# Performance work log

Hardware: AMD Instinct MI355X
Metric: run time of the kernel (lower is better)

## Reference

```python
import jax, jax.numpy as jnp
from jax import lax

D_MODEL = 1024
BATCH = 2
SEQ = 8192
DEPTH = 2

GRID_W = 64
CTX_LEN = 256
HEAD_DIM = 64
N_HEADS_A = 8
N_KV_A = 2
N_HEADS_B = 8
N_HEADS_C = 8
N_KV_C = 2
MIX_WIDTH = HEAD_DIM * (N_HEADS_A + N_HEADS_B + N_HEADS_C)
Q_BLOCK = 128
NB_ROWS = 8
NB_COLS = 16
WINDOW = 128
ROPE_THETA = 10000.0
EPS = 1e-6
IN_SIZES = (
    N_HEADS_A * HEAD_DIM, N_KV_A * HEAD_DIM, N_KV_A * HEAD_DIM,
    N_HEADS_B * HEAD_DIM, N_HEADS_B * HEAD_DIM, N_HEADS_B * HEAD_DIM,
    N_HEADS_C * HEAD_DIM, N_KV_C * HEAD_DIM, N_KV_C * HEAD_DIM,
    MIX_WIDTH,
)
IN_WIDTH = sum(IN_SIZES)


def rmsnorm(x, w):
    xf = x.astype(jnp.float32)
    y = xf * lax.rsqrt(jnp.mean(xf * xf, axis=-1, keepdims=True) + EPS)
    return y.astype(x.dtype) * w


def softmax_f32(s, dtype):
    return jax.nn.softmax(s.astype(jnp.float32), axis=-1).astype(dtype)


def heads(z, h):
    return z.reshape(z.shape[:-1] + (h, HEAD_DIM))


def split_cols(z):
    outs, off = [], 0
    for sz in IN_SIZES:
        outs.append(z[..., off:off + sz])
        off += sz
    return outs


def axial_rope(n, dtype):
    t = jnp.arange(n, dtype=jnp.int32)
    rows = (t // GRID_W).astype(jnp.float32)
    cols = (t % GRID_W).astype(jnp.float32)
    n_freq = HEAD_DIM // 4
    freq = ROPE_THETA ** (-jnp.arange(n_freq, dtype=jnp.float32) / n_freq)
    ang = jnp.concatenate([rows[:, None] * freq, cols[:, None] * freq], axis=-1)
    return jnp.cos(ang).astype(dtype), jnp.sin(ang).astype(dtype)


def apply_rope(x, cos, sin):
    x1, x2 = jnp.split(x, 2, axis=-1)
    c = cos[None, :, None, :]
    s = sin[None, :, None, :]
    return jnp.concatenate([x1 * c - x2 * s, x1 * s + x2 * c], axis=-1)


def global_gqa(q, k, v, qc, kc, vc, cos, sin, qn, kn, need_ctx):
    B, N = q.shape[0], q.shape[1]
    C = qc.shape[1]
    G = N_HEADS_A // N_KV_A
    scale = HEAD_DIM ** -0.5
    q = apply_rope(rmsnorm(heads(q, N_HEADS_A), qn), cos, sin) * scale
    k = apply_rope(rmsnorm(heads(k, N_KV_A), kn), cos, sin)
    v = heads(v, N_KV_A)
    qc = rmsnorm(heads(qc, N_HEADS_A), qn) * scale
    kc = rmsnorm(heads(kc, N_KV_A), kn)
    vc = heads(vc, N_KV_A)
    k_all = jnp.concatenate([k, kc], axis=1)
    v_all = jnp.concatenate([v, vc], axis=1)
    nblk = N // Q_BLOCK
    qb = q.reshape(B, nblk, Q_BLOCK, N_KV_A, G, HEAD_DIM).transpose(1, 0, 2, 3, 4, 5)

    def block(qi):
        s = jnp.einsum('bqhgd,bkhd->bhgqk', qi, k_all)
        p = softmax_f32(s, v_all.dtype)
        return jnp.einsum('bhgqk,bkhd->bqhgd', p, v_all)

    y = lax.map(block, qb).transpose(1, 0, 2, 3, 4, 5).reshape(B, N, N_HEADS_A * HEAD_DIM)
    yc = None
    if need_ctx:
        qcg = qc.reshape(B, C, N_KV_A, G, HEAD_DIM)
        p = softmax_f32(jnp.einsum('bqhgd,bkhd->bhgqk', qcg, kc), vc.dtype)
        yc = jnp.einsum('bhgqk,bkhd->bqhgd', p, vc).reshape(B, C, N_HEADS_A * HEAD_DIM)
    return y, yc


def neighbourhood_attn(q, k, v, qc, kc, vc, rpb, need_ctx):
    B, N = q.shape[0], q.shape[1]
    C = qc.shape[1]
    H = N_HEADS_B
    scale = HEAD_DIM ** -0.5
    rows = N // GRID_W
    kh = min(NB_ROWS, rows)
    kw = NB_COLS
    t = jnp.arange(N, dtype=jnp.int32)
    r = t // GRID_W
    col = t % GRID_W
    rs = jnp.clip(r - kh // 2, 0, rows - kh)
    cs = jnp.clip(col - kw // 2, 0, GRID_W - kw)
    key_r = rs[:, None, None] + jnp.arange(kh, dtype=jnp.int32)[None, :, None]
    key_c = cs[:, None, None] + jnp.arange(kw, dtype=jnp.int32)[None, None, :]
    idx = (key_r * GRID_W + key_c).reshape(N, kh * kw)
    rel = ((key_r - r[:, None, None] + NB_ROWS - 1) * (2 * NB_COLS - 1)
           + (key_c - col[:, None, None] + NB_COLS - 1)).reshape(N, kh * kw)
    rpb_flat = rpb.reshape(H, -1)
    q = heads(q, H) * scale
    k = heads(k, H)
    v = heads(v, H)
    qc = heads(qc, H) * scale
    kc = heads(kc, H)
    vc = heads(vc, H)
    nblk = N // Q_BLOCK
    kn = kh * kw
    xs = (q.reshape(B, nblk, Q_BLOCK, H, HEAD_DIM).transpose(1, 0, 2, 3, 4),
          idx.reshape(nblk, Q_BLOCK, kn), rel.reshape(nblk, Q_BLOCK, kn))

    def block(args):
        qi, ii, ri = args
        kg = jnp.take(k, ii, axis=1)
        vg = jnp.take(v, ii, axis=1)
        s_nb = jnp.einsum('bqhd,bqkhd->bhqk', qi, kg) + jnp.take(rpb_flat, ri, axis=1)[None]
        s_ctx = jnp.einsum('bqhd,bchd->bhqc', qi, kc)
        p = softmax_f32(jnp.concatenate([s_nb, s_ctx], axis=-1), v.dtype)
        return (jnp.einsum('bhqk,bqkhd->bqhd', p[..., :kn], vg)
                + jnp.einsum('bhqc,bchd->bqhd', p[..., kn:], vc))

    y = lax.map(block, xs).transpose(1, 0, 2, 3, 4).reshape(B, N, H * HEAD_DIM)
    yc = None
    if need_ctx:
        p = softmax_f32(jnp.einsum('bqhd,bchd->bhqc', qc, kc), vc.dtype)
        yc = jnp.einsum('bhqc,bchd->bqhd', p, vc).reshape(B, C, H * HEAD_DIM)
    return y, yc


def window_gqa(q, k, v, qc, kc, vc, cos, sin, sink, need_ctx):
    B, N = q.shape[0], q.shape[1]
    C = qc.shape[1]
    G = N_HEADS_C // N_KV_C
    scale = HEAD_DIM ** -0.5
    q = (apply_rope(heads(q, N_HEADS_C), cos, sin) * scale).reshape(B, N, N_KV_C, G, HEAD_DIM)
    k = apply_rope(heads(k, N_KV_C), cos, sin)
    v = heads(v, N_KV_C)
    qc = (heads(qc, N_HEADS_C) * scale).reshape(B, C, N_KV_C, G, HEAD_DIM)
    kc = heads(kc, N_KV_C)
    vc = heads(vc, N_KV_C)
    pad = ((0, 0), (WINDOW, WINDOW), (0, 0), (0, 0))
    kp = jnp.pad(k, pad)
    vp = jnp.pad(v, pad)
    span = Q_BLOCK + 2 * WINDOW
    sink_l = sink.astype(jnp.float32).reshape(N_KV_C, G)
    neg = jnp.finfo(jnp.float32).min
    nblk = N // Q_BLOCK
    qs = q.reshape(B, nblk, Q_BLOCK, N_KV_C, G, HEAD_DIM).transpose(1, 0, 2, 3, 4, 5)

    def block(args):
        i, qi = args
        start = i * Q_BLOCK
        kb = lax.dynamic_slice_in_dim(kp, start, span, axis=1)
        vb = lax.dynamic_slice_in_dim(vp, start, span, axis=1)
        qpos = start + jnp.arange(Q_BLOCK, dtype=jnp.int32)
        kpos = start - WINDOW + jnp.arange(span, dtype=jnp.int32)
        valid = (jnp.abs(qpos[:, None] - kpos[None, :]) <= WINDOW) & (kpos >= 0)[None, :] & (kpos < N)[None, :]
        s = jnp.where(valid, jnp.einsum('bqhgd,bkhd->bhgqk', qi, kb).astype(jnp.float32), neg)
        s_ctx = jnp.einsum('bqhgd,bkhd->bhgqk', qi, kc).astype(jnp.float32)
        s_sink = jnp.broadcast_to(sink_l[None, :, :, None, None], s.shape[:-1] + (1,))
        p = softmax_f32(jnp.concatenate([s, s_ctx, s_sink], axis=-1), v.dtype)
        return (jnp.einsum('bhgqk,bkhd->bqhgd', p[..., :span], vb)
                + jnp.einsum('bhgqk,bkhd->bqhgd', p[..., span:span + C], vc))

    y = lax.map(block, (jnp.arange(nblk, dtype=jnp.int32), qs))
    y = y.transpose(1, 0, 2, 3, 4, 5).reshape(B, N, N_HEADS_C * HEAD_DIM)
    yc = None
    if need_ctx:
        s = jnp.einsum('bqhgd,bkhd->bhgqk', qc, kc).astype(jnp.float32)
        s_sink = jnp.broadcast_to(sink_l[None, :, :, None, None], s.shape[:-1] + (1,))
        p = softmax_f32(jnp.concatenate([s, s_sink], axis=-1), vc.dtype)
        yc = jnp.einsum('bhgqk,bkhd->bqhgd', p[..., :C], vc).reshape(B, C, N_HEADS_C * HEAD_DIM)
    return y, yc


def layer(x, cx, c_silu, cctx_silu, norm_w, ada_w, ada_b, w_in, w_out, qn, kn, rpb, sink, cos, sin, need_ctx):
    mod = c_silu @ ada_w + ada_b
    mod_c = cctx_silu @ ada_w + ada_b
    shift, scale, gate = jnp.split(mod, 3, axis=-1)
    shift_c, scale_c, gate_c = jnp.split(mod_c, 3, axis=-1)
    hx = rmsnorm(x, norm_w) * (1 + scale[:, None, :]) + shift[:, None, :]
    hc = rmsnorm(cx, norm_w) * (1 + scale_c) + shift_c
    px = split_cols(hx @ w_in)
    pc = split_cols(hc @ w_in)
    ya, yca = global_gqa(px[0], px[1], px[2], pc[0], pc[1], pc[2], cos, sin, qn, kn, need_ctx)
    yb, ycb = neighbourhood_attn(px[3], px[4], px[5], pc[3], pc[4], pc[5], rpb, need_ctx)
    yc_, ycc = window_gqa(px[6], px[7], px[8], pc[6], pc[7], pc[8], cos, sin, sink, need_ctx)
    ux = jnp.concatenate([ya, yb, yc_], axis=-1) * jax.nn.silu(px[9])
    x = x + gate[:, None, :] * (ux @ w_out)
    if need_ctx:
        uc = jnp.concatenate([yca, ycb, ycc], axis=-1) * jax.nn.silu(pc[9])
        cx = cx + gate_c * (uc @ w_out)
    return x, cx


def setup_inputs(seed: int = 0) -> dict:
    key = jax.random.key(seed)
    ks = jax.random.split(key, 14)
    f32 = jnp.float32
    n_rel = (2 * NB_ROWS - 1, 2 * NB_COLS - 1)
    return {
        "x": jax.random.normal(ks[0], (BATCH, SEQ, D_MODEL), f32),
        "c": jax.random.normal(ks[1], (BATCH, D_MODEL), f32),
        "ctx": jax.random.normal(ks[2], (BATCH, CTX_LEN, D_MODEL), f32),
        "c_ctx": jax.random.normal(ks[3], (D_MODEL,), f32),
        "norm_w": 1.0 + 0.05 * jax.random.normal(ks[4], (DEPTH, D_MODEL), f32),
        "ada_w": jax.random.normal(ks[5], (DEPTH, D_MODEL, 3 * D_MODEL), f32) * D_MODEL ** -0.5,
        "ada_b": 0.02 * jax.random.normal(ks[6], (DEPTH, 3 * D_MODEL), f32),
        "w_in": jax.random.normal(ks[7], (DEPTH, D_MODEL, IN_WIDTH), f32) * D_MODEL ** -0.5,
        "w_out": jax.random.normal(ks[8], (DEPTH, MIX_WIDTH, D_MODEL), f32) * MIX_WIDTH ** -0.5,
        "q_norm_a": 1.0 + 0.05 * jax.random.normal(ks[9], (DEPTH, HEAD_DIM), f32),
        "k_norm_a": 1.0 + 0.05 * jax.random.normal(ks[10], (DEPTH, HEAD_DIM), f32),
        "rpb_b": 0.1 * jax.random.normal(ks[11], (DEPTH, N_HEADS_B) + n_rel, f32),
        "sink_c": 0.5 * jax.random.normal(ks[12], (DEPTH, N_HEADS_C), f32),
        "final_norm_w": 1.0 + 0.05 * jax.random.normal(ks[13], (D_MODEL,), f32),
    }


def reference(x, c, ctx, c_ctx, norm_w, ada_w, ada_b, w_in, w_out, q_norm_a, k_norm_a, rpb_b, sink_c, final_norm_w):
    n_tok = x.shape[1]
    cos, sin = axial_rope(n_tok, x.dtype)
    c_silu = jax.nn.silu(c)
    cctx_silu = jax.nn.silu(c_ctx)
    cx = ctx
    for l in range(DEPTH):
        x, cx = layer(x, cx, c_silu, cctx_silu, norm_w[l], ada_w[l], ada_b[l], w_in[l], w_out[l],
                      q_norm_a[l], k_norm_a[l], rpb_b[l], sink_c[l], cos, sin, l < DEPTH - 1)
    return rmsnorm(x, final_norm_w)
```

## Files before the change

### kernel.hip

```cpp
#include <hip/hip_runtime.h>
#include <cstdint>
#include <cstdio>

typedef unsigned short bf16_t;
typedef short bf16x8 __attribute__((ext_vector_type(8)));
typedef float f32x4 __attribute__((ext_vector_type(4)));
typedef unsigned u32x4 __attribute__((ext_vector_type(4)));
#define GAS __attribute__((address_space(1)))
#define LAS __attribute__((address_space(3)))

constexpr int DM = 1024, NB = 2, SEQ = 8192, CTX = 256;
constexpr int ML = NB * SEQ;
constexpr int MT = ML + NB * CTX;
constexpr int NIN = 4608, MIX = 1536;
constexpr int C_QA = 0, C_KA = 512, C_VA = 640, C_QB = 768, C_KB = 1280, C_VB = 1792, C_QC = 2304, C_KC = 2816, C_VC = 2944, C_G = 3072;
constexpr float LOG2E = 1.4426950408889634f;
constexpr float QSCALE = 0.125f * LOG2E;
constexpr float EPS = 1e-6f;
constexpr int NWAVES = 8, NTHREADS = 512;
#ifndef MK_PER_PHASE
#define MK_PER_PHASE 0
#endif
#ifndef PROBE_REP
#define PROBE_REP 0
// ... 350 lines not shown
#pragma unroll
    for (int j = 0; j < 4; ++j) { const int n = (lane >> 3) + 8 * j; const LAS float* s = scr + (8 * c) * 33 + n;
        u32x4 o; o.x = pk2(s[0 * 33], s[1 * 33]); o.y = pk2(s[2 * 33], s[3 * 33]); o.z = pk2(s[4 * 33], s[5 * 33]); o.w = pk2(s[6 * 33], s[7 * 33]);
        *(u32x4*)(WT + (size_t)(r0 + n) * K + k0 + 8 * c) = o; }
    LDS_WAIT(); asm volatile("" ::: "memory");
}

__device__ __forceinline__ void phase_prologue(const Ctx& F0, const float* w_in, const float* w_out, const float* c, const float* c_ctx, const float* ada_w, const float* ada_b,
                                               bf16_t* wtin, bf16_t* wtout, float* tab, float* mod) {
    const Ctx F = fresh(F0);
    LAS float* scr = (LAS float*)(F.lds + F.wave * 16384);
    const int gw = F.vcu * NWAVES + F.wave, NGW = F.G * NWAVES;
    constexpr int I_IN = (DM / 64) * (NIN / 32), I_OUT = (MIX / 64) * (DM / 32), NITEMS = 2 * (I_IN + I_OUT);
    for (int it = gw; it < NITEMS; it += NGW) {
        int r = it;
        if (r < I_IN) { p0_transpose_item<true>(w_in, DM, NIN, wtin, scr, r, F.lane); continue; } r -= I_IN;
        if (r < I_IN) { p0_transpose_item<true>(w_in + (size_t)DM * NIN, DM, NIN, wtin + (size_t)NIN * DM, scr, r, F.lane); continue; } r -= I_IN;
        if (r < I_OUT) { p0_transpose_item<false>(w_out, MIX, DM, wtout, scr, r, F.lane); continue; } r -= I_OUT;
        p0_transpose_item<false>(w_out + (size_t)MIX * DM, MIX, DM, wtout + (size_t)DM * MIX, scr, r, F.lane);
    }
    { const int idx = F.vcu * NTHREADS + F.tid;
      if (idx < 128 * 16) { const int pos = idx >> 4, i = idx & 15; const float freq = powf(10000.f, -(float)i / 16.f); const float ang = (float)pos * freq; tab[idx * 2] = cosf(ang); tab[idx * 2 + 1] = sinf(ang); } }
    { const int wk = F.vcu * 2 + (F.tid >> 8), NWK = F.G * 2, t = F.tid & 255;
      for (int it = wk; it < 2 * 16 * 12; it += NWK) {
          const int nb = it % 12, kc = (it / 12) % 16, l = it / 192; const int n = nb * 256 + t;
          float a0 = 0.f, a1 = 0.f, a2 = 0.f;
          const float* w = ada_w + ((size_t)l * DM + kc * 64) * 3072 + n;
#pragma unroll 8
          for (int k = 0; k < 64; ++k) { const float wv = w[(size_t)k * 3072]; const int kk = kc * 64 + k;
              a0 += silu_f(c[kk]) * wv; a1 += silu_f(c[DM + kk]) * wv; a2 += silu_f(c_ctx[kk]) * wv; }
          if (kc == 0) { const float bb = ada_b[l * 3072 + n]; a0 += bb; a1 += bb; a2 += bb; }
          float* p = mod + (size_t)l * 3 * 3072 + n;
          atomicAdd(p, a0); atomicAdd(p + 3072, a1); atomicAdd(p + 2 * 3072, a2);
      } }
}

__device__ __forceinline__ void phase_norm_mod(const Ctx& F0, const float* xlat, const float* xctx, const float* nw, const float* mod, bf16_t* HX) {
    const Ctx F = fresh(F0);
    const int gw = F.vcu * NWAVES + F.wave, NGW = F.G * NWAVES, lane = F.lane;
    for (int row = gw; row < MT; row += NGW) {
        const int v = row < ML ? row / SEQ : 2;
        const float* xr = row < ML ? xlat + (size_t)row * DM : xctx + (size_t)(row - ML) * DM;
        f32x4 xv[4]; float ss = 0.f;
#pragma unroll
        for (int j = 0; j < 4; ++j) { xv[j] = *(const f32x4*)(xr + 256 * j + 4 * lane); ss += xv[j][0] * xv[j][0] + xv[j][1] * xv[j][1] + xv[j][2] * xv[j][2] + xv[j][3] * xv[j][3]; }
        const float rstd = rsqrtf(wave_sum(ss) * (1.f / DM) + EPS);
        const float* shift = mod + (size_t)v * 3072; const float* scale = shift + 1024;
#pragma unroll
        for (int j = 0; j < 4; ++j) {
            const int k = 256 * j + 4 * lane;
            const f32x4 w = *(const f32x4*)(nw + k), sc = *(const f32x4*)(scale + k), sh = *(const f32x4*)(shift + k);
            float y[4];
#pragma unroll
            for (int e = 0; e < 4; ++e) y[e] = xv[j][e] * rstd * w[e] * (1.f + sc[e]) + sh[e];
            uint2 o; o.x = pk2(y[0], y[1]); o.y = pk2(y[2], y[3]);
            *(uint2*)(HX + (size_t)row * DM + k) = o;
        }
    }
}

namespace att {
typedef unsigned short bf16;
using bf16x8=__attribute__((ext_vector_type(8)))short;
using s16x4=__attribute__((ext_vector_type(4)))short;
using f32x16=__attribute__((ext_vector_type(16)))float;
using f32x4=__attribute__((ext_vector_type(4)))float;
using u32x4=__attribute__((ext_vector_type(4)))unsigned;
constexpr int PITCH=4608, UPITCH=1536, GCOL=3072;
constexpr int NW=8,QBLK=32,KVBLK=64;
constexpr int NSLOT=3, SLOTB=8192, OSTR=68  ;
constexpr int LDS_K=0, LDS_V=NSLOT*SLOTB, LDS_WS=2*NSLOT*SLOTB, LDS_OST=LDS_WS+NW*64*4, LDS_BYTES=LDS_OST+NW*32*OSTR*4;
constexpr int LDS_BETA=LDS_BYTES  , LDS_T=LDS_BETA+15*128*4  , LDS_TABLES_END=LDS_T+512;
static_assert(LDS_TABLES_END<=131072,"attention LDS map");
constexpr float L2E=1.4426950408889634f;
struct Unit {
  int type;
  int nt;
  int nlat;
  int ctx0, lat0;
  int first;
  int kcol, vcol;
  int qrow0, tq0;
  int h0, gqa;
};
__device__ __forceinline__ int crow(int r,int hi){return (r&3)+8*(r>>2)+4*hi;}
#define SBAR() __builtin_amdgcn_sched_barrier(0)
__device__ __forceinline__ void glds16(const void*gsrc,unsigned lds_dst){unsigned keep;
  asm volatile("s_mov_b32 %0, m0\n\ts_mov_b32 m0, %2\n\ts_nop 0\n\tglobal_load_lds_dwordx4 %1, off\n\ts_mov_b32 m0, %0":"=&s"(keep):"v"(gsrc),"s"(lds_dst):"memory");}
__device__ __forceinline__ float max3f(float a,float b,float c){float r;asm("v_max3_f32 %0, %1, %2, %3":"=v"(r):"v"(a),"v"(b),"v"(c));return r;}
__device__ __forceinline__ float max2f(float a,float b){float r;asm("v_max_f32_e32 %0, %1, %2":"=v"(r):"v"(a),"v"(b));return r;}
__device__ __forceinline__ float fadd_s(float a,float b){float r;asm("v_add_f32_e32 %0, %1, %2":"=v"(r):"v"(a),"v"(b));return r;}
__device__ __forceinline__ float fsub_s(float a,float b){float r;asm("v_sub_f32_e32 %0, %1, %2":"=v"(r):"v"(a),"v"(b));return r;}
typedef float f32x2_t __attribute__((ext_vector_type(2))); typedef __bf16 bf16x2_t __attribute__((ext_vector_type(2)));
__device__ __forceinline__ unsigned cvtpk_s(float lo,float hi){f32x2_t v={lo,hi};bf16x2_t b=__builtin_convertvector(v,bf16x2_t);return __builtin_bit_cast(unsigned,b);}
#define WAIT_BAR(N) asm volatile("s_waitcnt vmcnt(" #N ") lgkmcnt(0)\n\ts_barrier":::"memory")
__device__ __forceinline__ void qkt(f32x16&p0,f32x16&p1,const char*Kslot,const bf16x8*qr,const f32x16&negm,int r32,int hi){
  const char*kb=Kslot+hi*1024+r32*16;
  #pragma unroll
  for(int d0=0;d0<4;++d0){
    const bf16x8 b0=*reinterpret_cast<const bf16x8*>(kb+d0*2048);
    const bf16x8 b1=*reinterpret_cast<const bf16x8*>(kb+d0*2048+512);
    if(d0==0){p0=__builtin_amdgcn_mfma_f32_32x32x16_bf16(b0,qr[0],negm,0,0,0);p1=__builtin_amdgcn_mfma_f32_32x32x16_bf16(b1,qr[0],negm,0,0,0);}
    else{p0=__builtin_amdgcn_mfma_f32_32x32x16_bf16(b0,qr[d0],p0,0,0,0);p1=__builtin_amdgcn_mfma_f32_32x32x16_bf16(b1,qr[d0],p1,0,0,0);}}
}
typedef __attribute__((address_space(3))) const char* lds_cptr;
typedef short v4i16_t __attribute__((ext_vector_type(4)));
__device__ __forceinline__ void kload8(bf16x8*kf,lds_cptr kp){
  kf[0]=*(const __attribute__((address_space(3))) bf16x8*)(kp);      kf[1]=*(const __attribute__((address_space(3))) bf16x8*)(kp+512);
  kf[2]=*(const __attribute__((address_space(3))) bf16x8*)(kp+2048); kf[3]=*(const __attribute__((address_space(3))) bf16x8*)(kp+2560);
  kf[4]=*(const __attribute__((address_space(3))) bf16x8*)(kp+4096); kf[5]=*(const __attribute__((address_space(3))) bf16x8*)(kp+4608);
  kf[6]=*(const __attribute__((address_space(3))) bf16x8*)(kp+6144); kf[7]=*(const __attribute__((address_space(3))) bf16x8*)(kp+6656);
}
__device__ __forceinline__ void kload2(bf16x8*kf,lds_cptr kp,int j){ kf[2*j]=*(const __attribute__((address_space(3))) bf16x8*)(kp+j*2048); kf[2*j+1]=*(const __attribute__((address_space(3))) bf16x8*)(kp+j*2048+512); }
__device__ __forceinline__ s16x4 vtr(lds_cptr p){ return __builtin_bit_cast(s16x4,__builtin_amdgcn_ds_read_tr16_b64_v4i16((__attribute__((address_space(3))) v4i16_t*)p)); }
__device__ __forceinline__ float rowmax(const f32x16&p0,const f32x16&p1){
  float a=max3f(p0[0],p0[1],p1[0]),b=max3f(p0[2],p0[3],p1[1]);a=max3f(a,p1[2],p1[3]);
  #pragma unroll
  for(int r=4;r<16;r+=4){a=max3f(a,p0[r],p0[r+1]);b=max3f(b,p0[r+2],p0[r+3]);a=max3f(a,p1[r],p1[r+1]);b=max3f(b,p1[r+2],p1[r+3]);}
  const float m=max2f(a,b);
  float ma,mb; swap32(m,ma,mb); return max2f(ma,mb);
}
__device__ __forceinline__ void pv(f32x16*o,int vb,bf16x8 pa0,bf16x8 pa1,bf16x8 pa2,bf16x8 pa3){
  #pragma unroll
  for(int d0=0;d0<2;++d0){s16x4 lo[4],hi[4];
    #pragma unroll
    for(int ks=0;ks<4;++ks){
      asm volatile("ds_read_b64_tr_b16 %0,%1 offset:%c2":"=&v"(lo[ks]):"v"(vb),"i"(d0*4096+ks*1024):"memory");
      asm volatile("ds_read_b64_tr_b16 %0,%1 offset:%c2":"=&v"(hi[ks]):"v"(vb),"i"(d0*4096+ks*1024+512):"memory");}
    asm volatile("s_waitcnt lgkmcnt(0)":::"memory");SBAR();
    #define PK(k) (bf16x8){lo[k][0],lo[k][1],lo[k][2],lo[k][3],hi[k][0],hi[k][1],hi[k][2],hi[k][3]}
    o[d0]=__builtin_amdgcn_mfma_f32_32x32x16_bf16(pa0,PK(0),o[d0],0,0,0);
    o[d0]=__builtin_amdgcn_mfma_f32_32x32x16_bf16(pa1,PK(1),o[d0],0,0,0);
    o[d0]=__builtin_amdgcn_mfma_f32_32x32x16_bf16(pa2,PK(2),o[d0],0,0,0);
    o[d0]=__builtin_amdgcn_mfma_f32_32x32x16_bf16(pa3,PK(3),o[d0],0,0,0);
    #undef PK
  }
}
template<int TYPE> __device__ __forceinline__ void amask(f32x16&c0,f32x16&c1,int li,int nlat,int mA,int mB,int u0,int u1,const char*shm){
  const float NEG=-INFINITY;
  bool dead = li>=nlat;
  if(TYPE==1) dead = dead || (unsigned)(li-u0)>=8u;
  if(TYPE==2&&!dead){ const int d=64*li-u0; if(d>=-97&&d<=65) return; }
  if(dead){
    #pragma unroll
    for(int r=0;r<16;++r){c0[r]=NEG;c1[r]=NEG;}
    return; }
  if(TYPE==1){
    const float*brow=(const float*)(shm+LDS_BETA)+(li-u1+7)*128+mB;
    const float*trow=(const float*)(shm+LDS_T)+mA;
    #pragma unroll
    for(int r=0;r<16;++r){ const int kk0=(r&3)+8*(r>>2); c0[r]+=brow[kk0]+trow[kk0]; c1[r]+=brow[kk0+32]+trow[kk0+32]; }
  } else {
    const int base=mA+64*li;
    #pragma unroll
    for(int r=0;r<16;++r){ const int kk0=(r&3)+8*(r>>2);
      if((unsigned)(kk0+base)>256u)c0[r]=NEG; if((unsigned)(kk0+32+base)>256u)c1[r]=NEG; }
  }
}

template<int TYPE,int THRL,bool NOMAX> __device__ __forceinline__ void attn_unit(const Unit&ud,const bf16*__restrict__ P,bf16*__restrict__ U,const float*rpbl,const float*sinkl,char*shm,const int wid){
  int lane; asm volatile("v_mbcnt_lo_u32_b32 %0, -1, 0\n\tv_mbcnt_hi_u32_b32 %0, -1, %0":"=v"(lane));
  const int tid=wid*64+lane,r32=lane&31,hi=lane>>5;
  const int hq=ud.gqa?ud.h0+(wid&3):ud.h0, qoff=ud.gqa?32*(wid>>2):32*wid;
  const int qcol=(TYPE==0?0:TYPE==1?768:2304)+hq*64, ucol=TYPE*512+hq*64;
  const long qrow=ud.qrow0+qoff;
  const bf16*Qw=P+qrow*PITCH+qcol;
  const unsigned lds0=(unsigned)(uintptr_t)shm;
  float*wsf=(float*)(shm+LDS_WS)+wid*64;
  const bf16*ksrc=P+(long)lane*PITCH+ud.kcol+wid*8;
  const bf16*vsrc=P+(long)(16*(wid&3)+(lane>>2))*PITCH+ud.vcol+(wid>>2)*32+(lane&3)*8;
  const unsigned kdst=lds0+LDS_K+wid*1024, vdst=lds0+LDS_V+wid*1024;
  const int NT=ud.nt, nlat=ud.nlat;
  #define TROW(t) ((long)(((t)<4)?(ud.ctx0+64*(t)):(ud.lat0+64*((((t)-4)<nlat)?((t)-4):(nlat-1)))))
  #define DMA_K(t,slot) glds16(ksrc+TROW(t)*PITCH,(unsigned)__builtin_amdgcn_readfirstlane(kdst+(slot)))
  #define DMA_V(t,slot) glds16(vsrc+TROW(t)*PITCH,(unsigned)__builtin_amdgcn_readfirstlane(vdst+(slot)))
  const int vb0=(int)(lds0+LDS_V)+((lane>>4)&1)*32+(lane&3)*8+(4*hi+((lane&15)>>2))*64;
  const char*Kbase=shm+LDS_K; bf16x8 kf[8];
  const lds_cptr shm3=(lds_cptr)shm; const lds_cptr kp0=shm3+LDS_K+hi*1024+r32*16; const lds_cptr vp0=shm3+LDS_V+((lane>>4)&1)*32+(lane&3)*8+(4*hi+((lane&15)>>2))*64;
  int mA=0,mB=0,u0=0,u1=0;
  if(TYPE==1){ const int tqw=ud.tq0+qoff, qg=tqw>>6, qc=(tqw&63)+r32; int rs=qg-4; rs=rs<0?0:(rs>120?120:rs);
    int cs=qc-8; cs=cs<0?0:(cs>48?48:cs); mA=48-cs+4*hi; mB=63-qc+4*hi; u0=rs-ud.first; u1=qg-ud.first;
    float*btw=(float*)(shm+LDS_BETA); for(int i=tid;i<15*128;i+=512){ const int d=i>>7, ti=(i&127)-48; btw[i]=(ti>=0&&ti<=30)?rpbl[hq*465+d*31+ti]*L2E:0.f; } }
  if(TYPE==2){ const int tq=ud.tq0+qoff+r32; mA=4*hi-(tq-64*ud.first)+128; u0=ud.tq0+qoff-64*ud.first; }
  DMA_K(0,0);DMA_V(0,0);DMA_K(1,SLOTB);
  bf16x8 qr[4];
  #pragma unroll
  for(int d0=0;d0<4;++d0)qr[d0]=*reinterpret_cast<const bf16x8*>(&Qw[(long)r32*PITCH+d0*16+hi*8]);
  constexpr bool UNEG=(TYPE==0)&&!NOMAX;
  float mhat=0.f,l_reg=0.f;f32x16 o[2],negm; { float z=0.f; asm volatile("":"+v"(z));
    _Pragma("unroll") for(int r=0;r<16;++r){o[0][r]=z;o[1][r]=z;negm[r]=z;} }
  if(UNEG)asm volatile("":"+v"(negm));
  #define NEGM (UNEG?negm:(f32x16){})
  #define AMASK(P0,P1,t) do{ if(TYPE!=0){ if((t)>=4) amask<TYPE>(P0,P1,(t)-4,nlat,mA,mB,u0,u1,shm); _Pragma("unroll") for(int r=0;r<16;++r){P0[r]-=mhat;P1[r]-=mhat;} } }while(0)
  bool resc=false;
  #define START(P0,P1) do{ resc=false; if(!NOMAX){ const float rm=rowmax(P0,P1); \
    { const float dl=rm; mhat=fadd_s(mhat,dl); \
      _Pragma("unroll") for(int r=0;r<16;++r){P0[r]=fsub_s(P0[r],dl);P1[r]=fsub_s(P1[r],dl);} \
      if(UNEG){ _Pragma("unroll") for(int r=0;r<16;++r)negm[r]=-mhat; asm volatile("":"+v"(negm)); } } } \
    _Pragma("unroll") for(int r=0;r<16;++r)P0[r]=__builtin_amdgcn_exp2f(P0[r]); }while(0)
  #define RESC() do{ if(!NOMAX&&resc){ asm volatile("s_waitcnt lgkmcnt(0)":::"memory"); \
      _Pragma("unroll") for(int d_=0;d_<2;++d_) _Pragma("unroll") for(int r=0;r<16;++r)o[d_][r]*=wsf[crow(r,hi)]; } }while(0)
  f32x16 pA0,pA1,pB0,pB1;
  int sl_prev=0,sl_cur=0,sl_next=SLOTB;
  #define ROT() do{sl_prev=sl_cur;sl_cur=sl_next;sl_next=(sl_next==(NSLOT-1)*SLOTB)?0:sl_next+SLOTB;}while(0)
  DMA_K(2,2*SLOTB);
  WAIT_BAR(3);
  qkt(pA0,pA1,Kbase,qr,NEGM,r32,hi);asm volatile("s_nop 15\n\ts_nop 7":"+v"(pA0),"+v"(pA1));
  START(pA0,pA1);
  _Pragma("unroll") for(int r=0;r<16;++r)pA1[r]=__builtin_amdgcn_exp2f(pA1[r]);
  WAIT_BAR(0);
  DMA_K(3,0);DMA_V(1,SLOTB);
  ROT();
  kload8(kf,kp0+sl_cur);
  WAIT_BAR(2);
  s16x4 vlo[8],vhi[8]; u32x4 pw0,pw1,pw2,pw3;
  #define PKW(P,B) cvtpk_s(P[B],P[B+1])
  #define PAF(k) __builtin_bit_cast(bf16x8,pw##k)
  #define VFR(i) (bf16x8){vlo[i][0],vlo[i][1],vlo[i][2],vlo[i][3],vhi[i][0],vhi[i][1],vhi[i][2],vhi[i][3]}
  #define PIN(x) asm volatile("":"+v"(x))
  #define MX3(a,b,c) __builtin_fmaxf(__builtin_fmaxf((a),(b)),(c))
  #define GAPA(MF,A0,A1,A2,A3,W0,W1,PW) do{ MF; sacc+=A0; sacc+=A1; sacc+=A2; sacc+=A3; PIN(sacc); W0; W1; PIN(PW); SBAR(); }while(0)
  #define EX(v) __builtin_amdgcn_exp2f(v)
  #define GAPB(MF,X,B) do{ MF; X[B]=EX(X[B]); X[B+1]=EX(X[B+1]); X[B+2]=EX(X[B+2]); X[B+3]=EX(X[B+3]); PIN(X); SBAR(); }while(0)
  #define VRD(i) do{ vlo[i]=vtr(vp_+(((i)>>2)*4096+((i)&3)*1024)); vhi[i]=vtr(vp_+(((i)>>2)*4096+((i)&3)*1024+512)); }while(0)
  #define KRD(G,j) do{ if(G){ kload2(kf,kp0+sl_next,j); SBAR(); } }while(0)
  #define STEP(C0,C1,P0,P1,t,GK,GV,GL) do{ SBAR(); \
    const lds_cptr vp_=vp0+sl_prev; \
    VRD(0); SBAR(); float sacc=(P0[0]+P0[1]); \
    GAPA(C0=__builtin_amdgcn_mfma_f32_32x32x16_bf16(kf[0],qr[0],NEGM,0,0,0), P0[2],P0[3],P0[4],P0[5],     pw0[0]=PKW(P0,0), pw0[1]=PKW(P0,2), pw0); \
    VRD(4); SBAR(); GAPA(C1=__builtin_amdgcn_mfma_f32_32x32x16_bf16(kf[1],qr[0],NEGM,0,0,0), P0[6],P0[7],P0[8],P0[9],     pw0[2]=PKW(P0,4), pw0[3]=PKW(P0,6), pw0); \
    VRD(1); SBAR(); GAPA(C0=__builtin_amdgcn_mfma_f32_32x32x16_bf16(kf[2],qr[1],C0,0,0,0),   P0[10],P0[11],P0[12],P0[13], pw1[0]=PKW(P0,8), pw1[1]=PKW(P0,10), pw1); \
    VRD(5); SBAR(); GAPA(C1=__builtin_amdgcn_mfma_f32_32x32x16_bf16(kf[3],qr[1],C1,0,0,0),   P0[14],P0[15],P1[0],P1[1],   pw1[2]=PKW(P0,12),pw1[3]=PKW(P0,14), pw1); \
    VRD(2); SBAR(); GAPA(C0=__builtin_amdgcn_mfma_f32_32x32x16_bf16(kf[4],qr[2],C0,0,0,0),   P1[2],P1[3],P1[4],P1[5],     pw2[0]=PKW(P1,0), pw2[1]=PKW(P1,2), pw2); \
    VRD(6); SBAR(); GAPA(C1=__builtin_amdgcn_mfma_f32_32x32x16_bf16(kf[5],qr[2],C1,0,0,0),   P1[6],P1[7],P1[8],P1[9],     pw2[2]=PKW(P1,4), pw2[3]=PKW(P1,6), pw2); \
    VRD(3); SBAR(); GAPA(C0=__builtin_amdgcn_mfma_f32_32x32x16_bf16(kf[6],qr[3],C0,0,0,0),   P1[10],P1[11],P1[12],P1[13], pw3[0]=PKW(P1,8), pw3[1]=PKW(P1,10), pw3); \
    VRD(7); SBAR(); GAPA(C1=__builtin_amdgcn_mfma_f32_32x32x16_bf16(kf[7],qr[3],C1,0,0,0),   P1[14],P1[15],0.f,0.f,       pw3[2]=PKW(P1,12),pw3[3]=PKW(P1,14), pw3); \
    l_reg+=sacc; \
    if(GK){DMA_K((t)+3,sl_cur);} if(GV){DMA_V((t)+1,sl_next);} \
    AMASK(C0,C1,t); \
    if(!NOMAX){ float a=MX3(C0[0],C0[1],C1[0]),b=MX3(C0[2],C0[3],C1[1]); a=MX3(a,C1[2],C1[3]); \
      _Pragma("unroll") for(int r=4;r<16;r+=4){a=MX3(a,C0[r],C0[r+1]);b=MX3(b,C0[r+2],C0[r+3]);a=MX3(a,C1[r],C1[r+1]);b=MX3(b,C1[r+2],C1[r+3]);} \
      float rm=__builtin_fmaxf(a,b); { float ma_,mb_; swap32(rm,ma_,mb_); rm=__builtin_fmaxf(ma_,mb_); } \
      resc=false; \
      if(__builtin_expect(__any(rm>(float)THRL),0)){ const float dl=__builtin_fmaxf(rm,0.f); mhat+=dl; \
        _Pragma("unroll") for(int r=0;r<16;++r){C0[r]-=dl;C1[r]-=dl;} \
        if(UNEG){ _Pragma("unroll") for(int r=0;r<16;++r)negm[r]=-mhat; asm volatile("":"+v"(negm)); } \
        const float f=__builtin_amdgcn_exp2f(-dl); l_reg*=f; if(hi==0)wsf[r32]=f; resc=true; } } \
    SBAR(); \
    GAPB(o[0]=__builtin_amdgcn_mfma_f32_32x32x16_bf16(PAF(0),VFR(0),o[0],0,0,0), C0,0); \
    GAPB(o[1]=__builtin_amdgcn_mfma_f32_32x32x16_bf16(PAF(0),VFR(4),o[1],0,0,0), C0,4); \
    KRD(GL,0); GAPB(o[0]=__builtin_amdgcn_mfma_f32_32x32x16_bf16(PAF(1),VFR(1),o[0],0,0,0), C0,8); \
    KRD(GL,1); GAPB(o[1]=__builtin_amdgcn_mfma_f32_32x32x16_bf16(PAF(1),VFR(5),o[1],0,0,0), C0,12); \
    KRD(GL,2); GAPB(o[0]=__builtin_amdgcn_mfma_f32_32x32x16_bf16(PAF(2),VFR(2),o[0],0,0,0), C1,0); \
    KRD(GL,3); GAPB(o[1]=__builtin_amdgcn_mfma_f32_32x32x16_bf16(PAF(2),VFR(6),o[1],0,0,0), C1,4); \
    GAPB(o[0]=__builtin_amdgcn_mfma_f32_32x32x16_bf16(PAF(3),VFR(3),o[0],0,0,0), C1,8); \
    GAPB(o[1]=__builtin_amdgcn_mfma_f32_32x32x16_bf16(PAF(3),VFR(7),o[1],0,0,0), C1,12); \
    }while(0)
  int t=1;
  if(TYPE==0){
    for(;t+5<NT;t+=2){
      STEP(pB0,pB1,pA0,pA1,t,true,true,true);     WAIT_BAR(2); RESC(); ROT();
      STEP(pA0,pA1,pB0,pB1,t+1,true,true,true);   WAIT_BAR(2); RESC(); ROT();
    }
  }
  #define ENDW(tt) do{ if((tt)+3<NT){WAIT_BAR(2);} else if((tt)+2<NT){WAIT_BAR(1);} else {WAIT_BAR(0);} }while(0)
  for(;t+1<NT;t+=2){
    STEP(pB0,pB1,pA0,pA1,t,(t+3<NT),(t+1<NT),(t+1<NT));       ENDW(t);   RESC(); ROT();
    STEP(pA0,pA1,pB0,pB1,t+1,(t+4<NT),(t+2<NT),(t+2<NT));     ENDW(t+1); RESC(); ROT();
  }
  STEP(pB0,pB1,pA0,pA1,NT-1,false,false,false); RESC();
  { float sacc=pB0[0]+pB0[1]; _Pragma("unroll") for(int r=2;r<16;++r)sacc+=pB0[r]; _Pragma("unroll") for(int r=0;r<16;++r)sacc+=pB1[r]; l_reg+=sacc;
    pw0=(u32x4){PKW(pB0,0),PKW(pB0,2),PKW(pB0,4),PKW(pB0,6)};pw1=(u32x4){PKW(pB0,8),PKW(pB0,10),PKW(pB0,12),PKW(pB0,14)};pw2=(u32x4){PKW(pB1,0),PKW(pB1,2),PKW(pB1,4),PKW(pB1,6)};pw3=(u32x4){PKW(pB1,8),PKW(pB1,10),PKW(pB1,12),PKW(pB1,14)};
    SBAR(); pv(o,vb0+sl_cur,PAF(0),PAF(1),PAF(2),PAF(3)); }
  #undef PKW
  #undef PAF
  #undef VFR
  #undef PIN
  #undef MX3
  #undef GAPA
  #undef GAPB
  #undef EX
  #undef VRD
  #undef KRD
  #undef STEP
  #undef ENDW
  { float la,lb; swap32(l_reg,la,lb); l_reg=la+lb; }
  if(TYPE==2) l_reg+=__builtin_amdgcn_exp2f(sinkl[hq]*L2E-mhat);
  if(hi==0)wsf[32+r32]=l_reg;asm volatile("s_waitcnt lgkmcnt(0)":::"memory");
  float rli[16];
  #pragma unroll
  for(int r=0;r<16;++r)rli[r]=__builtin_amdgcn_rcpf(wsf[32+crow(r,hi)]);
  { float*stg=(float*)(shm+LDS_OST)+wid*(32*OSTR);
    #pragma unroll
    for(int r=0;r<16;++r){const int orow=crow(r,hi);
      #pragma unroll
      for(int d0=0;d0<2;++d0)stg[orow*OSTR+d0*32+r32]=o[d0][r]*rli[r];}
    asm volatile("s_waitcnt lgkmcnt(0)":::"memory");
    #pragma unroll
    for(int i=0;i<4;++i){const int row=i*8+(lane>>3),ch=lane&7;
      const f32x4 a=*(const f32x4*)(stg+row*OSTR+ch*8), b=*(const f32x4*)(stg+row*OSTR+ch*8+4);
      const u32x4 g=*(const u32x4*)(P+(qrow+row)*PITCH+GCOL+ucol+ch*8);
      u32x4 w;
      w.x=cvtpk_s(a[0]*__uint_as_float(g.x<<16),a[1]*__uint_as_float(g.x&0xffff0000u)); w.y=cvtpk_s(a[2]*__uint_as_float(g.y<<16),a[3]*__uint_as_float(g.y&0xffff0000u));
      w.z=cvtpk_s(b[0]*__uint_as_float(g.z<<16),b[1]*__uint_as_float(g.z&0xffff0000u)); w.w=cvtpk_s(b[2]*__uint_as_float(g.w<<16),b[3]*__uint_as_float(g.w&0xffff0000u));
      *(u32x4*)(U+(qrow+row)*UPITCH+ucol+ch*8)=w; } }
  asm volatile("s_waitcnt lgkmcnt(0)\n\ts_barrier":::"memory");
  #undef TROW
  #undef DMA_K
  #undef DMA_V
  #undef AMASK
  #undef START
  #undef NEGM
  #undef RESC
  #undef ROT
}
constexpr int THRL_DEFAULT=8;
__device__ __forceinline__ Unit unit_A(int ua){ Unit u; const int b=ua>>8,h=(ua>>5)&7,qb=ua&31; u.type=0; u.nt=132; u.nlat=128; u.ctx0=16384+256*b; u.lat0=8192*b; u.first=0;
  u.kcol=512+64*(h>>2); u.vcol=640+64*(h>>2); u.qrow0=8192*b+256*qb; u.tq0=256*qb; u.h0=h; u.gqa=0; return u; }
__device__ __forceinline__ Unit unit_B(int ub){ Unit u; const int b=ub>>8,h=(ub>>5)&7,qb=ub&31; u.type=1;
  int f=4*qb-4; f=f<0?0:(f>120?120:f); int l=4*qb+3-4; l=l<0?0:(l>120?120:l); l+=7;
  u.first=f; u.nlat=l-f+1; u.nt=(4+u.nlat+1)&~1; u.ctx0=16384+256*b; u.lat0=8192*b+64*f;
  u.kcol=1280+64*h; u.vcol=1792+64*h; u.qrow0=8192*b+256*qb; u.tq0=256*qb; u.h0=h; u.gqa=0; return u; }
__device__ __forceinline__ Unit unit_C(int uc){ Unit u; const int b=uc>>8,kvh=(uc>>7)&1,qb=uc&127; u.type=2;
  const int f=qb-2<0?0:qb-2, l=qb+2>127?127:qb+2;
  u.first=f; u.nlat=l-f+1; u.nt=(4+u.nlat+1)&~1; u.ctx0=16384+256*b; u.lat0=8192*b+64*f;
  u.kcol=2816+64*kvh; u.vcol=2944+64*kvh; u.qrow0=8192*b+64*qb; u.tq0=64*qb; u.h0=4*kvh; u.gqa=1; return u; }
__device__ __forceinline__ Unit unit_ctx(int ux){ Unit u; const int type=ux>>4,b=(ux>>3)&1,h=ux&7; u.type=type; u.nt=4; u.nlat=0; u.ctx0=16384+256*b; u.lat0=0; u.first=0;
  const int kvh=(type==1)?h:(h>>2); u.kcol=(type==0?512:type==1?1280:2816)+64*kvh; u.vcol=(type==0?640:type==1?1792:2944)+64*kvh;
  u.qrow0=16384+256*b; u.tq0=0; u.h0=h; u.gqa=0; return u; }
__device__ __forceinline__ void run_unit(const Unit&u,const bf16*P,bf16*U,const float*rpbl,const float*sinkl,char*lds,const int wid,const bool nomaxA){
  if(u.type==0){ if(nomaxA) attn_unit<0,THRL_DEFAULT,true>(u,P,U,rpbl,sinkl,lds,wid); else attn_unit<0,THRL_DEFAULT,false>(u,P,U,rpbl,sinkl,lds,wid); }
  else if(u.type==1) attn_unit<1,THRL_DEFAULT,false>(u,P,U,rpbl,sinkl,lds,wid);
  else attn_unit<2,THRL_DEFAULT,false>(u,P,U,rpbl,sinkl,lds,wid);
}
__device__ __forceinline__ void attn_phase(int vcu,int G,const bf16*P,bf16*U,const float*rpbl,const float*sinkl,const float*qnl,const float*knl,bool need_ctx,char*lds,const int wid){
  bool nomaxA; { const int l=lane_id_fresh(); float a=fabsf(qnl[l]),b=fabsf(knl[l]);
    a=wave_max(a); b=wave_max(b);
    nomaxA=__builtin_amdgcn_readfirstlane((int)(11.6f*a*b<80.f))!=0;
    float*tt=(float*)(lds+LDS_T); { const int i=wid*64+l; if(i<128){ const int x=i-48; tt[i]=(x>=0&&x<16)?0.f:-INFINITY; } }
    __syncthreads(); }
  for(int rep=0;rep<((PROBE_REP&16)?2:1);++rep) for(int ua=2*vcu;ua<512;ua+=2*G){ run_unit(unit_A(ua),P,U,rpbl,sinkl,lds,wid,nomaxA); run_unit(unit_A(ua+1),P,U,rpbl,sinkl,lds,wid,nomaxA); }
  for(int rep=0;rep<((PROBE_REP&32)?2:1);++rep) for(int ub=2*vcu;ub<512;ub+=2*G){ run_unit(unit_B(ub),P,U,rpbl,sinkl,lds,wid,nomaxA); run_unit(unit_B(ub+1),P,U,rpbl,sinkl,lds,wid,nomaxA); }
  for(int rep=0;rep<((PROBE_REP&64)?2:1);++rep) for(int uc=2*vcu;uc<512;uc+=2*G){ run_unit(unit_C(uc),P,U,rpbl,sinkl,lds,wid,nomaxA); run_unit(unit_C(uc+1),P,U,rpbl,sinkl,lds,wid,nomaxA); }
  if(need_ctx) for(int ux=vcu;ux<48;ux+=G) run_unit(unit_ctx(ux),P,U,rpbl,sinkl,lds,wid,nomaxA);
}
#undef SBAR
#undef WAIT_BAR
}

__device__ __forceinline__ void phase_final_norm(const Ctx& F0, float* x, const float* w) {
    const Ctx F = fresh(F0);
    const int gw = F.vcu * NWAVES + F.wave, NGW = F.G * NWAVES, lane = F.lane;
    for (int row = gw; row < ML; row += NGW) {
        float* xr = x + (size_t)row * DM;
        f32x4 xv[4]; float ss = 0.f;
#pragma unroll
        for (int j = 0; j < 4; ++j) { xv[j] = *(const f32x4*)(xr + 256 * j + 4 * lane); ss += xv[j][0] * xv[j][0] + xv[j][1] * xv[j][1] + xv[j][2] * xv[j][2] + xv[j][3] * xv[j][3]; }
        const float rstd = rsqrtf(wave_sum(ss) * (1.f / DM) + EPS);
#pragma unroll
        for (int j = 0; j < 4; ++j) { const f32x4 wv = *(const f32x4*)(w + 256 * j + 4 * lane); f32x4 y = xv[j] * rstd * wv; *(f32x4*)(xr + 256 * j + 4 * lane) = y; }
    }
}

__device__ __forceinline__ void ctx_out_proj(const Ctx& F0, const bf16_t* U, const bf16_t* WT, const float* mod, const float* xctx_in, float* xctx_out) {
    const Ctx F = fresh(F0);
    const int lane = F.lane, fr = lane & 15, fq = lane >> 4, w = F.wave;
    LAS float* red = (LAS float*)F.lds;
    for (int it = F.vcu; it < 256; it += F.G) {
        const int row0 = ML + (it >> 4) * 32, col0 = (it & 15) * 64;
        f32x4 acc[2][4];
#pragma unroll
        for (int m = 0; m < 2; ++m)
#pragma unroll
            for (int n = 0; n < 4; ++n) acc[m][n] = (f32x4){0.f, 0.f, 0.f, 0.f};
        const bf16_t* ap = U + (size_t)(row0 + fr) * MIX + w * 192 + 8 * fq;
        const bf16_t* bp = WT + (size_t)(col0 + fr) * MIX + w * 192 + 8 * fq;
#pragma unroll
        for (int k0 = 0; k0 < 192; k0 += 32) {
            bf16x8 a[2], b[4];
#pragma unroll
            for (int m = 0; m < 2; ++m) a[m] = *(const bf16x8*)(ap + (size_t)(16 * m) * MIX + k0);
#pragma unroll
            for (int n = 0; n < 4; ++n) b[n] = *(const bf16x8*)(bp + (size_t)(16 * n) * MIX + k0);
#pragma unroll
            for (int m = 0; m < 2; ++m)
#pragma unroll
                for (int n = 0; n < 4; ++n) acc[m][n] = __builtin_amdgcn_mfma_f32_16x16x32_bf16(a[m], b[n], acc[m][n], 0, 0, 0);
        }
#pragma unroll
        for (int m = 0; m < 2; ++m)
#pragma unroll
            for (int n = 0; n < 4; ++n)
#pragma unroll
                for (int r = 0; r < 4; ++r) red[(w * 32 + 16 * m + 4 * fq + r) * 64 + 16 * n + fr] = acc[m][n][r];
        __syncthreads();
        const float* gate = mod + 2 * 3072 + 2048;
#pragma unroll
        for (int j = 0; j < 4; ++j) {
            const int idx = F.tid + 512 * j, row = idx >> 6, col = idx & 63;
            float s = 0.f;
#pragma unroll
            for (int ww = 0; ww < 8; ++ww) s += red[(ww * 32 + row) * 64 + col];
            const size_t o = (size_t)(row0 - ML + row) * DM + col0 + col;
            xctx_out[o] = xctx_in[o] + gate[col0 + col] * s;
        }
        __syncthreads();
    }
}

struct Args { const float* in[14]; float* out; unsigned char* ws; int ph_lo, ph_hi; };
__global__ void __launch_bounds__(NTHREADS, 2) fwd_kernel(Args args) {
    extern __shared__ __attribute__((aligned(16))) unsigned char lds[];
    Ctx F;
    F.lds = (LAS unsigned char*)lds;
    F.wave = __builtin_amdgcn_readfirstlane((int)threadIdx.x >> 6); F.lane = lane_id_fresh(); F.tid = F.wave * 64 + F.lane;
    F.G = gridDim.x; { const int bx = blockIdx.x; F.vcu = (F.G % 8 == 0) ? (bx % 8) * (F.G / 8) + bx / 8 : bx; }
    volatile LAS unsigned* MISC = (volatile LAS unsigned*)(F.lds + MISC_OFF);
    for (int u = F.tid; u < (LDS_BYTES - LDSCTL_OFF) / 4; u += NTHREADS) ((LAS unsigned*)(F.lds + LDSCTL_OFF))[u] = 0u;
    __syncthreads();
    unsigned char* ws = args.ws;
    unsigned* ctl = (unsigned*)(ws + WS_CTL);
    XcdBarrier bar; bar.bar = ctl + CW_BAR; bar.x = 0; bar.st = nullptr;
    if (!MK_PER_PHASE) bar = xcd_barrier_post(ctl + CW_BAR, MISC + 8);
    const float* x = args.in[0]; const float* c = args.in[1]; const float* ctxin = args.in[2]; const float* c_ctx = args.in[3];
    const float* norm_w = args.in[4]; const float* ada_w = args.in[5]; const float* ada_b = args.in[6];
    const float* w_in = args.in[7]; const float* w_out = args.in[8]; const float* qn = args.in[9]; const float* kn = args.in[10];
    const float* rpb = args.in[11]; const float* sink = args.in[12]; const float* fnw = args.in[13];
// ... 60 lines not shown
```

Baseline: 1.320 ms.

## Prefetch next attention unit's context K/V during current unit tail and interleave unit types

Restructures the attention phase so each CU walks a fixed sequence of A, B, C (and optionally ctx) units per virtual index, and during the last step of a unit issues the DMA for the next unit's first K/V tiles into the rotating LDS ring. The ring position is carried across units so the prefetched slots line up. It also skips rebuilding the B relative-bias table when the head is unchanged and hoists the gate loads ahead of the epilogue. The aim is to hide the per-unit pipeline startup latency and redundant bias setup, at the cost of more complex cross-unit LDS slot bookkeeping and a changed work interleaving across CUs.

```diff
diff --git a/kernel.hip b/kernel.hip
--- a/kernel.hip
+++ b/kernel.hip
@@ -456,6 +456,7 @@
   int kcol, vcol;
   int qrow0, tq0;
   int h0, gqa;
+  int bias_build;
 };
 __device__ __forceinline__ int crow(int r,int hi){return (r&3)+8*(r>>2)+4*hi;}
 #define SBAR() __builtin_amdgcn_sched_barrier(0)
@@ -532,7 +533,7 @@
   }
 }
 
-template<int TYPE,int THRL,bool NOMAX> __device__ __forceinline__ void attn_unit(const Unit&ud,const bf16*__restrict__ P,bf16*__restrict__ U,const float*rpbl,const float*sinkl,char*shm,const int wid){
+template<int TYPE,int THRL,bool NOMAX> __device__ __forceinline__ void attn_unit(const Unit&ud,const Unit&nx,const bool has_nx,const bool pre,int&ring,const bf16*__restrict__ P,bf16*__restrict__ U,const float*rpbl,const float*sinkl,char*shm,const int wid){
   int lane; asm volatile("v_mbcnt_lo_u32_b32 %0, -1, 0\n\tv_mbcnt_hi_u32_b32 %0, -1, %0":"=v"(lane));
   const int tid=wid*64+lane,r32=lane&31,hi=lane>>5;
   const int hq=ud.gqa?ud.h0+(wid&3):ud.h0, qoff=ud.gqa?32*(wid>>2):32*wid;
@@ -554,9 +555,10 @@
   int mA=0,mB=0,u0=0,u1=0;
   if(TYPE==1){ const int tqw=ud.tq0+qoff, qg=tqw>>6, qc=(tqw&63)+r32; int rs=qg-4; rs=rs<0?0:(rs>120?120:rs);
     int cs=qc-8; cs=cs<0?0:(cs>48?48:cs); mA=48-cs+4*hi; mB=63-qc+4*hi; u0=rs-ud.first; u1=qg-ud.first;
-    float*btw=(float*)(shm+LDS_BETA); for(int i=tid;i<15*128;i+=512){ const int d=i>>7, ti=(i&127)-48; btw[i]=(ti>=0&&ti<=30)?rpbl[hq*465+d*31+ti]*L2E:0.f; } }
+    float*btw=(float*)(shm+LDS_BETA); if(ud.bias_build) for(int i=tid;i<15*128;i+=512){ const int d=i>>7, ti=(i&127)-48; btw[i]=(ti>=0&&ti<=30)?rpbl[hq*465+d*31+ti]*L2E:0.f; } }
   if(TYPE==2){ const int tq=ud.tq0+qoff+r32; mA=4*hi-(tq-64*ud.first)+128; u0=ud.tq0+qoff-64*ud.first; }
-  DMA_K(0,0);DMA_V(0,0);DMA_K(1,SLOTB);
+  const int r0=ring, r1=(r0==(NSLOT-1)*SLOTB)?0:r0+SLOTB, r2=(r1==(NSLOT-1)*SLOTB)?0:r1+SLOTB;
+  if(!pre){DMA_K(0,r0);DMA_V(0,r0);DMA_K(1,r1);}
   bf16x8 qr[4];
   #pragma unroll
   for(int d0=0;d0<4;++d0)qr[d0]=*reinterpret_cast<const bf16x8*>(&Qw[(long)r32*PITCH+d0*16+hi*8]);
@@ -575,15 +577,15 @@
   #define RESC() do{ if(!NOMAX&&resc){ asm volatile("s_waitcnt lgkmcnt(0)":::"memory"); \
       _Pragma("unroll") for(int d_=0;d_<2;++d_) _Pragma("unroll") for(int r=0;r<16;++r)o[d_][r]*=wsf[crow(r,hi)]; } }while(0)
   f32x16 pA0,pA1,pB0,pB1;
-  int sl_prev=0,sl_cur=0,sl_next=SLOTB;
+  int sl_prev=r0,sl_cur=r0,sl_next=r1;
   #define ROT() do{sl_prev=sl_cur;sl_cur=sl_next;sl_next=(sl_next==(NSLOT-1)*SLOTB)?0:sl_next+SLOTB;}while(0)
-  DMA_K(2,2*SLOTB);
+  if(!pre)DMA_K(2,r2);
   WAIT_BAR(3);
-  qkt(pA0,pA1,Kbase,qr,NEGM,r32,hi);asm volatile("s_nop 15\n\ts_nop 7":"+v"(pA0),"+v"(pA1));
+  qkt(pA0,pA1,Kbase+r0,qr,NEGM,r32,hi);asm volatile("s_nop 15\n\ts_nop 7":"+v"(pA0),"+v"(pA1));
   START(pA0,pA1);
   _Pragma("unroll") for(int r=0;r<16;++r)pA1[r]=__builtin_amdgcn_exp2f(pA1[r]);
   WAIT_BAR(0);
-  DMA_K(3,0);DMA_V(1,SLOTB);
+  DMA_K(3,r0);DMA_V(1,r1);
   ROT();
   kload8(kf,kp0+sl_cur);
   WAIT_BAR(2);
@@ -642,7 +644,15 @@
     STEP(pB0,pB1,pA0,pA1,t,(t+3<NT),(t+1<NT),(t+1<NT));       ENDW(t);   RESC(); ROT();
     STEP(pA0,pA1,pB0,pB1,t+1,(t+4<NT),(t+2<NT),(t+2<NT));     ENDW(t+1); RESC(); ROT();
   }
+  { const int n0=sl_next, n1=(n0==(NSLOT-1)*SLOTB)?0:n0+SLOTB, n2=(n1==(NSLOT-1)*SLOTB)?0:n1+SLOTB;
+    if(has_nx){ const bf16*nk=P+(long)lane*PITCH+nx.kcol+wid*8+(long)nx.ctx0*PITCH; const bf16*nv=P+(long)(16*(wid&3)+(lane>>2))*PITCH+nx.vcol+(wid>>2)*32+(lane&3)*8+(long)nx.ctx0*PITCH;
+      glds16(nk,(unsigned)__builtin_amdgcn_readfirstlane(kdst+n0)); glds16(nv,(unsigned)__builtin_amdgcn_readfirstlane(vdst+n0));
+      glds16(nk+64L*PITCH,(unsigned)__builtin_amdgcn_readfirstlane(kdst+n1)); glds16(nk+128L*PITCH,(unsigned)__builtin_amdgcn_readfirstlane(kdst+n2)); }
+    ring=n0; }
   STEP(pB0,pB1,pA0,pA1,NT-1,false,false,false); RESC();
+  u32x4 gq[4];
+  #pragma unroll
+  for(int i=0;i<4;++i) gq[i]=*(const u32x4*)(P+(qrow+i*8+(lane>>3))*PITCH+GCOL+ucol+(lane&7)*8);
   { float sacc=pB0[0]+pB0[1]; _Pragma("unroll") for(int r=2;r<16;++r)sacc+=pB0[r]; _Pragma("unroll") for(int r=0;r<16;++r)sacc+=pB1[r]; l_reg+=sacc;
     pw0=(u32x4){PKW(pB0,0),PKW(pB0,2),PKW(pB0,4),PKW(pB0,6)};pw1=(u32x4){PKW(pB0,8),PKW(pB0,10),PKW(pB0,12),PKW(pB0,14)};pw2=(u32x4){PKW(pB1,0),PKW(pB1,2),PKW(pB1,4),PKW(pB1,6)};pw3=(u32x4){PKW(pB1,8),PKW(pB1,10),PKW(pB1,12),PKW(pB1,14)};
     SBAR(); pv(o,vb0+sl_cur,PAF(0),PAF(1),PAF(2),PAF(3)); }
@@ -673,7 +683,7 @@
     #pragma unroll
     for(int i=0;i<4;++i){const int row=i*8+(lane>>3),ch=lane&7;
       const f32x4 a=*(const f32x4*)(stg+row*OSTR+ch*8), b=*(const f32x4*)(stg+row*OSTR+ch*8+4);
-      const u32x4 g=*(const u32x4*)(P+(qrow+row)*PITCH+GCOL+ucol+ch*8);
+      const u32x4 g=gq[i];
       u32x4 w;
       w.x=cvtpk_s(a[0]*__uint_as_float(g.x<<16),a[1]*__uint_as_float(g.x&0xffff0000u)); w.y=cvtpk_s(a[2]*__uint_as_float(g.y<<16),a[3]*__uint_as_float(g.y&0xffff0000u));
       w.z=cvtpk_s(b[0]*__uint_as_float(g.z<<16),b[1]*__uint_as_float(g.z&0xffff0000u)); w.w=cvtpk_s(b[2]*__uint_as_float(g.w<<16),b[3]*__uint_as_float(g.w&0xffff0000u));
@@ -690,33 +700,36 @@
 }
 constexpr int THRL_DEFAULT=8;
 __device__ __forceinline__ Unit unit_A(int ua){ Unit u; const int b=ua>>8,h=(ua>>5)&7,qb=ua&31; u.type=0; u.nt=132; u.nlat=128; u.ctx0=16384+256*b; u.lat0=8192*b; u.first=0;
-  u.kcol=512+64*(h>>2); u.vcol=640+64*(h>>2); u.qrow0=8192*b+256*qb; u.tq0=256*qb; u.h0=h; u.gqa=0; return u; }
+  u.kcol=512+64*(h>>2); u.vcol=640+64*(h>>2); u.qrow0=8192*b+256*qb; u.tq0=256*qb; u.h0=h; u.gqa=0; u.bias_build=0; return u; }
 __device__ __forceinline__ Unit unit_B(int ub){ Unit u; const int b=ub>>8,h=(ub>>5)&7,qb=ub&31; u.type=1;
   int f=4*qb-4; f=f<0?0:(f>120?120:f); int l=4*qb+3-4; l=l<0?0:(l>120?120:l); l+=7;
   u.first=f; u.nlat=l-f+1; u.nt=(4+u.nlat+1)&~1; u.ctx0=16384+256*b; u.lat0=8192*b+64*f;
-  u.kcol=1280+64*h; u.vcol=1792+64*h; u.qrow0=8192*b+256*qb; u.tq0=256*qb; u.h0=h; u.gqa=0; return u; }
+  u.kcol=1280+64*h; u.vcol=1792+64*h; u.qrow0=8192*b+256*qb; u.tq0=256*qb; u.h0=h; u.gqa=0; u.bias_build=1; return u; }
 __device__ __forceinline__ Unit unit_C(int uc){ Unit u; const int b=uc>>8,kvh=(uc>>7)&1,qb=uc&127; u.type=2;
   const int f=qb-2<0?0:qb-2, l=qb+2>127?127:qb+2;
   u.first=f; u.nlat=l-f+1; u.nt=(4+u.nlat+1)&~1; u.ctx0=16384+256*b; u.lat0=8192*b+64*f;
-  u.kcol=2816+64*kvh; u.vcol=2944+64*kvh; u.qrow0=8192*b+64*qb; u.tq0=64*qb; u.h0=4*kvh; u.gqa=1; return u; }
+  u.kcol=2816+64*kvh; u.vcol=2944+64*kvh; u.qrow0=8192*b+64*qb; u.tq0=64*qb; u.h0=4*kvh; u.gqa=1; u.bias_build=0; return u; }
 __device__ __forceinline__ Unit unit_ctx(int ux){ Unit u; const int type=ux>>4,b=(ux>>3)&1,h=ux&7; u.type=type; u.nt=4; u.nlat=0; u.ctx0=16384+256*b; u.lat0=0; u.first=0;
   const int kvh=(type==1)?h:(h>>2); u.kcol=(type==0?512:type==1?1280:2816)+64*kvh; u.vcol=(type==0?640:type==1?1792:2944)+64*kvh;
-  u.qrow0=16384+256*b; u.tq0=0; u.h0=h; u.gqa=0; return u; }
-__device__ __forceinline__ void run_unit(const Unit&u,const bf16*P,bf16*U,const float*rpbl,const float*sinkl,char*lds,const int wid,const bool nomaxA){
-  if(u.type==0){ if(nomaxA) attn_unit<0,THRL_DEFAULT,true>(u,P,U,rpbl,sinkl,lds,wid); else attn_unit<0,THRL_DEFAULT,false>(u,P,U,rpbl,sinkl,lds,wid); }
-  else if(u.type==1) attn_unit<1,THRL_DEFAULT,false>(u,P,U,rpbl,sinkl,lds,wid);
-  else attn_unit<2,THRL_DEFAULT,false>(u,P,U,rpbl,sinkl,lds,wid);
-}
+  u.qrow0=16384+256*b; u.tq0=0; u.h0=h; u.gqa=0; u.bias_build=1; return u; }
+__device__ __forceinline__ void run_unit(const Unit&u,const Unit&nx,const bool has_nx,const bool pre,int&ring,const bf16*P,bf16*U,const float*rpbl,const float*sinkl,char*lds,const int wid,const bool nomaxA){
+  if(u.type==0){ if(nomaxA) attn_unit<0,THRL_DEFAULT,true>(u,nx,has_nx,pre,ring,P,U,rpbl,sinkl,lds,wid); else attn_unit<0,THRL_DEFAULT,false>(u,nx,has_nx,pre,ring,P,U,rpbl,sinkl,lds,wid); }
+  else if(u.type==1) attn_unit<1,THRL_DEFAULT,false>(u,nx,has_nx,pre,ring,P,U,rpbl,sinkl,lds,wid);
+  else attn_unit<2,THRL_DEFAULT,false>(u,nx,has_nx,pre,ring,P,U,rpbl,sinkl,lds,wid);
+}
+__device__ __forceinline__ Unit get_unit(int vv,int i){ if(i<2) return unit_A(2*vv+i); if(i<4){ Unit u=unit_B(2*vv+i-2); u.bias_build=(i==2)?1:0; return u; } if(i<6) return unit_C(2*vv+i-4); return unit_ctx(vv); }
 __device__ __forceinline__ void attn_phase(int vcu,int G,const bf16*P,bf16*U,const float*rpbl,const float*sinkl,const float*qnl,const float*knl,bool need_ctx,char*lds,const int wid){
   bool nomaxA; { const int l=lane_id_fresh(); float a=fabsf(qnl[l]),b=fabsf(knl[l]);
     a=wave_max(a); b=wave_max(b);
     nomaxA=__builtin_amdgcn_readfirstlane((int)(11.6f*a*b<80.f))!=0;
     float*tt=(float*)(lds+LDS_T); { const int i=wid*64+l; if(i<128){ const int x=i-48; tt[i]=(x>=0&&x<16)?0.f:-INFINITY; } }
     __syncthreads(); }
-  for(int rep=0;rep<((PROBE_REP&16)?2:1);++rep) for(int ua=2*vcu;ua<512;ua+=2*G){ run_unit(unit_A(ua),P,U,rpbl,sinkl,lds,wid,nomaxA); run_unit(unit_A(ua+1),P,U,rpbl,sinkl,lds,wid,nomaxA); }
-  for(int rep=0;rep<((PROBE_REP&32)?2:1);++rep) for(int ub=2*vcu;ub<512;ub+=2*G){ run_unit(unit_B(ub),P,U,rpbl,sinkl,lds,wid,nomaxA); run_unit(unit_B(ub+1),P,U,rpbl,sinkl,lds,wid,nomaxA); }
-  for(int rep=0;rep<((PROBE_REP&64)?2:1);++rep) for(int uc=2*vcu;uc<512;uc+=2*G){ run_unit(unit_C(uc),P,U,rpbl,sinkl,lds,wid,nomaxA); run_unit(unit_C(uc+1),P,U,rpbl,sinkl,lds,wid,nomaxA); }
-  if(need_ctx) for(int ux=vcu;ux<48;ux+=G) run_unit(unit_ctx(ux),P,U,rpbl,sinkl,lds,wid,nomaxA);
+  int ring=0; bool pre=false;
+  for(int vv=vcu;vv<256;vv+=G){
+    const int n=6+((need_ctx&&vv<48)?1:0);
+    for(int i=0;i<n;++i){
+      const Unit cur=get_unit(vv,i); const bool has_nx=i+1<n; const Unit nx=get_unit(vv,has_nx?i+1:i);
+      run_unit(cur,nx,has_nx,pre,ring,P,U,rpbl,sinkl,lds,wid,nomaxA); pre=has_nx; } }
 }
 #undef SBAR
 #undef WAIT_BAR
```

Result: no change. 1.308 ms (-0.9%).
